# Performance work log

Measured on AMD Instinct MI355X. Metric: run time of the kernel, lower is better.

## Reference

```python
import jax, jax.numpy as jnp
from jax import lax
import numpy as np

D_MODEL = 1024
BATCH = 32
SEQ = 256
DEPTH = 2
DEC_BATCH = 8
DEC_SEQ = 4096
PAST_LEN = 512

GRID_W = 64
D_A = 512
CONV_A = 31
D_B = 512
CONV_B = 3
N_HEADS = 8
HEAD_DIM = 64
D_C = N_HEADS * HEAD_DIM
WIN_ROWS = 8
WIN_COLS = 16
Q_BLOCK_COLS = 16
K_BLOCK_COLS = 32
N_COL_BLOCKS = GRID_W // Q_BLOCK_COLS
D_FF = 2816
N_MOD = 9
N_IN = 2 * D_A + 3 * D_B + 3 * D_C + 3 * D_MODEL
CTX_Q_BLOCK = 128
EPS = 1e-6
NEG_INF = -1e30


def _rms(x, g):
    xf = x.astype(jnp.float32)
    y = xf * lax.rsqrt(jnp.mean(jnp.square(xf), axis=-1, keepdims=True) + EPS)
    return (y * g.astype(jnp.float32)).astype(x.dtype)


def _layer_norm(x, g, b):
    xf = x.astype(jnp.float32)
    mu = jnp.mean(xf, axis=-1, keepdims=True)
    xc = xf - mu
    y = xc * lax.rsqrt(jnp.mean(jnp.square(xc), axis=-1, keepdims=True) + EPS)
    return (y * g.astype(jnp.float32) + b.astype(jnp.float32)).astype(x.dtype)


def _swiglu(u, w_gate, w_up, w_down):
    return (jax.nn.silu(u @ w_gate) * (u @ w_up)) @ w_down


def _modulation(cvec, w_ada, b_ada):
    m = (jax.nn.silu(cvec) @ w_ada + b_ada).reshape(cvec.shape[0], N_MOD, D_MODEL)
    return [m[:, i][:, None, :] for i in range(N_MOD)]


def _dwconv(x, w, b=None):
    k = w.shape[0]
    y = lax.conv_general_dilated(
        x, w[:, None, :].astype(x.dtype), window_strides=(1,),
        padding=[(k // 2, k // 2)], dimension_numbers=('NWC', 'WIO', 'NWC'),
        feature_group_count=x.shape[-1])
    return y if b is None else y + b


def _project(u, w_in):
    sizes = [D_A, D_A, D_B, D_B, D_B, D_C, D_C, D_C, D_MODEL, D_MODEL]
    idx = [int(i) for i in np.cumsum(sizes)]
    return jnp.split(u @ w_in, idx, axis=-1)


def _heads(t):
    return t.reshape(*t.shape[:-1], N_HEADS, HEAD_DIM)


def _context_attention(q, k, v):
    b, t = q.shape[:2]
    scale = HEAD_DIM ** -0.5
    qb = q.reshape(b, t // CTX_Q_BLOCK, CTX_Q_BLOCK, N_HEADS, HEAD_DIM).transpose(1, 0, 2, 3, 4)

    def block(qi):
        s = jnp.einsum('bqhd,bkhd->bhqk', qi, k).astype(jnp.float32) * scale
        p = jax.nn.softmax(s, axis=-1).astype(v.dtype)
        return jnp.einsum('bhqk,bkhd->bqhd', p, v)

    o = lax.map(block, qb)
    return o.transpose(1, 0, 2, 3, 4).reshape(b, t, D_C)


def _neighbourhood_attention(q, k, v, k_ctx, v_ctx, rpb):
    b, t = q.shape[:2]
    rows = t // GRID_W
    kr = min(WIN_ROWS, rows)
    n_loc = kr * K_BLOCK_COLS
    scale = HEAD_DIM ** -0.5
    qg = q.reshape(b, rows, N_COL_BLOCKS, Q_BLOCK_COLS, N_HEADS, HEAD_DIM)
    kg = k.reshape(b, rows, GRID_W, N_HEADS, HEAD_DIM)
    vg = v.reshape(b, rows, GRID_W, N_HEADS, HEAD_DIM)
    q_cols = np.arange(GRID_W).reshape(N_COL_BLOCKS, Q_BLOCK_COLS)
    win_start = np.clip(q_cols - WIN_COLS // 2, 0, GRID_W - WIN_COLS)
    blk_start = np.clip(np.arange(N_COL_BLOCKS) * Q_BLOCK_COLS - WIN_COLS // 2, 0, GRID_W - K_BLOCK_COLS)
    k_cols = blk_start[:, None] + np.arange(K_BLOCK_COLS)
    kc = k_cols[:, None, :]
    col_valid = (kc >= win_start[..., None]) & (kc < win_start[..., None] + WIN_COLS)
    mask = jnp.asarray(np.broadcast_to(col_valid[:, :, None, :],
                                       (N_COL_BLOCKS, Q_BLOCK_COLS, kr, K_BLOCK_COLS))
                       .reshape(N_COL_BLOCKS, Q_BLOCK_COLS, n_loc))
    dc = np.clip(kc - q_cols[..., None], -(WIN_COLS - 1), WIN_COLS - 1) + WIN_COLS - 1
    col_bias = rpb[:, :, dc]

    def row(r):
        rs = jnp.clip(r - kr // 2, 0, rows - kr)
        k_rows = lax.dynamic_slice_in_dim(kg, rs, kr, axis=1)
        v_rows = lax.dynamic_slice_in_dim(vg, rs, kr, axis=1)
        k_loc = jnp.take(k_rows, k_cols, axis=2).transpose(0, 2, 1, 3, 4, 5).reshape(
            b, N_COL_BLOCKS, n_loc, N_HEADS, HEAD_DIM)
        v_loc = jnp.take(v_rows, k_cols, axis=2).transpose(0, 2, 1, 3, 4, 5).reshape(
            b, N_COL_BLOCKS, n_loc, N_HEADS, HEAD_DIM)
        dr = rs + jnp.arange(kr) - r + WIN_ROWS - 1
        bias = jnp.take(col_bias, dr, axis=1).transpose(0, 2, 3, 1, 4).reshape(
            N_HEADS, N_COL_BLOCKS, Q_BLOCK_COLS, n_loc)
        qr = lax.dynamic_index_in_dim(qg, r, axis=1, keepdims=False)
        s_loc = jnp.einsum('bjqhd,bjkhd->bhjqk', qr, k_loc).astype(jnp.float32) * scale \
            + bias.astype(jnp.float32)
        s_loc = jnp.where(mask, s_loc, NEG_INF)
        s_ctx = jnp.einsum('bjqhd,bphd->bhjqp', qr, k_ctx).astype(jnp.float32) * scale
        p = jax.nn.softmax(jnp.concatenate([s_loc, s_ctx], axis=-1), axis=-1).astype(v.dtype)
        o = jnp.einsum('bhjqk,bjkhd->bjqhd', p[..., :n_loc], v_loc) \
            + jnp.einsum('bhjqp,bphd->bjqhd', p[..., n_loc:], v_ctx)
        return o.reshape(b, GRID_W, N_HEADS, HEAD_DIM)

    o = lax.map(row, jnp.arange(rows))
    return o.transpose(1, 0, 2, 3, 4).reshape(b, t, D_C)


def _layer(x, mods, p, ctx_kv):
    sh1, sc1, g1, sh2, sc2, g2, sh3, sc3, g3 = mods
    u = _rms(x, p['g_ff1']) * (1 + sc1) + sh1
    x = x + 0.5 * g1 * _swiglu(u, p['w_ff1_gate'], p['w_ff1_up'], p['w_ff1_down'])

    u = _rms(x, p['g_mix']) * (1 + sc2) + sh2
    a_val, a_gate, b_g, c_g, h_b, q, k, v, ga, gb, gc = _project(u, p['w_in'])
    ha = _dwconv(a_val * jax.nn.sigmoid(a_gate), p['conv_a_w'], p['conv_a_b'])
    ya = jax.nn.silu(_layer_norm(ha, p['ln_a_g'], p['ln_a_b'])) @ p['w_a_out']
    yb = (b_g * _dwconv(c_g * h_b, p['conv_b_w'])) @ p['w_b_out']
    q = _rms(_heads(q), p['q_norm_g'])
    k = _rms(_heads(k), p['k_norm_g'])
    v = _heads(v)
    if ctx_kv is None:
        o = _context_attention(q, k, v)
        new_kv = (k, v)
    else:
        o = _neighbourhood_attention(q, k, v, ctx_kv[0], ctx_kv[1], p['rpb'])
        new_kv = None
    yc = o @ p['w_c_out']
    m = jax.nn.sigmoid(ga) * ya + jax.nn.sigmoid(gb) * yb + jax.nn.sigmoid(gc) * yc
    x = x + g2 * (m @ p['w_merge'])

    u = _rms(x, p['g_ff2']) * (1 + sc3) + sh3
    x = x + 0.5 * g3 * _swiglu(u, p['w_ff2_gate'], p['w_ff2_up'], p['w_ff2_down'])
    return x, new_kv


def setup_inputs(seed: int = 0) -> dict:
    key = jax.random.key(seed)
    ks = jax.random.split(key, 32)
    f32 = jnp.float32

    def nrm(k, shape, scale):
        return jax.random.normal(k, shape, f32) * scale

    L, D = DEPTH, D_MODEL
    return {
        "x_prompt": nrm(ks[0], (BATCH, SEQ, D), 1.0),
        "x_sample": nrm(ks[1], (DEC_BATCH, DEC_SEQ, D), 1.0),
        "cache_k": nrm(ks[2], (DEC_BATCH, DEPTH, PAST_LEN, N_HEADS, HEAD_DIM), 1.0),
        "cache_v": nrm(ks[3], (DEC_BATCH, DEPTH, PAST_LEN, N_HEADS, HEAD_DIM), 1.0),
        "c": nrm(ks[4], (DEC_BATCH, D), 1.0),
        "c_ctx": nrm(ks[5], (D,), 1.0),
        "w_ada": nrm(ks[6], (L, D, N_MOD * D), 0.5 * D ** -0.5),
        "b_ada": nrm(ks[7], (L, N_MOD * D), 0.02),
        "g_ff1": 1.0 + nrm(ks[8], (L, D), 0.02),
        "w_ff1_gate": nrm(ks[9], (L, D, D_FF), D ** -0.5),
        "w_ff1_up": nrm(ks[10], (L, D, D_FF), D ** -0.5),
        "w_ff1_down": nrm(ks[11], (L, D_FF, D), D_FF ** -0.5),
        "g_mix": 1.0 + nrm(ks[12], (L, D), 0.02),
        "w_in": nrm(ks[13], (L, D, N_IN), D ** -0.5),
        "conv_a_w": nrm(ks[14], (L, CONV_A, D_A), CONV_A ** -0.5),
        "conv_a_b": nrm(ks[15], (L, D_A), 0.02),
        "ln_a_g": 1.0 + nrm(ks[16], (L, D_A), 0.02),
        "ln_a_b": nrm(ks[17], (L, D_A), 0.02),
        "w_a_out": nrm(ks[18], (L, D_A, D), D_A ** -0.5),
        "conv_b_w": nrm(ks[19], (L, CONV_B, D_B), CONV_B ** -0.5),
        "w_b_out": nrm(ks[20], (L, D_B, D), D_B ** -0.5),
        "q_norm_g": 1.0 + nrm(ks[21], (L, HEAD_DIM), 0.02),
        "k_norm_g": 1.0 + nrm(ks[22], (L, HEAD_DIM), 0.02),
        "rpb": nrm(ks[23], (L, N_HEADS, 2 * WIN_ROWS - 1, 2 * WIN_COLS - 1), 0.1),
        "w_c_out": nrm(ks[24], (L, D_C, D), D_C ** -0.5),
        "w_merge": nrm(ks[25], (L, D, D), D ** -0.5),
        "g_ff2": 1.0 + nrm(ks[26], (L, D), 0.02),
        "w_ff2_gate": nrm(ks[27], (L, D, D_FF), D ** -0.5),
        "w_ff2_up": nrm(ks[28], (L, D, D_FF), D ** -0.5),
        "w_ff2_down": nrm(ks[29], (L, D_FF, D), D_FF ** -0.5),
    }


def reference(x_prompt, x_sample, cache_k, cache_v, c, c_ctx, w_ada, b_ada,
              g_ff1, w_ff1_gate, w_ff1_up, w_ff1_down, g_mix, w_in,
              conv_a_w, conv_a_b, ln_a_g, ln_a_b, w_a_out, conv_b_w, w_b_out,
              q_norm_g, k_norm_g, rpb, w_c_out, w_merge,
              g_ff2, w_ff2_gate, w_ff2_up, w_ff2_down):
    h_ctx = x_prompt
    h_lat = x_sample
    new_ks = []
    new_vs = []
    for l in range(DEPTH):
        p = {
            'g_ff1': g_ff1[l], 'w_ff1_gate': w_ff1_gate[l], 'w_ff1_up': w_ff1_up[l],
            'w_ff1_down': w_ff1_down[l], 'g_mix': g_mix[l], 'w_in': w_in[l],
            'conv_a_w': conv_a_w[l], 'conv_a_b': conv_a_b[l], 'ln_a_g': ln_a_g[l],
            'ln_a_b': ln_a_b[l], 'w_a_out': w_a_out[l], 'conv_b_w': conv_b_w[l],
            'w_b_out': w_b_out[l], 'q_norm_g': q_norm_g[l], 'k_norm_g': k_norm_g[l],
            'rpb': rpb[l], 'w_c_out': w_c_out[l], 'w_merge': w_merge[l],
            'g_ff2': g_ff2[l], 'w_ff2_gate': w_ff2_gate[l], 'w_ff2_up': w_ff2_up[l],
            'w_ff2_down': w_ff2_down[l],
        }
        mods_ctx = _modulation(c_ctx[None, :], w_ada[l], b_ada[l])
        mods_lat = _modulation(c, w_ada[l], b_ada[l])
        h_ctx, kv = _layer(h_ctx, mods_ctx, p, None)
        new_ks.append(kv[0])
        new_vs.append(kv[1])
        h_lat, _ = _layer(h_lat, mods_lat, p, (cache_k[:, l], cache_v[:, l]))
    new_k = jnp.stack(new_ks, axis=1)
    new_v = jnp.stack(new_vs, axis=1)
    return (h_ctx, h_lat, new_k, new_v)
```

## Files before the change

kernel.hip:

```cpp
#include <hip/hip_runtime.h>
#include <hip/hip_cooperative_groups.h>
#include <cstdio>
#include <cstdint>
namespace cg = cooperative_groups;

#define LAS __attribute__((address_space(3)))
typedef unsigned short bf16_t;
typedef short bf16x8 __attribute__((ext_vector_type(8)));
typedef short s16x4 __attribute__((ext_vector_type(4)));
typedef float f32x4 __attribute__((ext_vector_type(4)));
typedef unsigned u32x4 __attribute__((ext_vector_type(4)));
typedef unsigned u32x2 __attribute__((ext_vector_type(2)));

constexpr int DM = 1024, NCTX = 8192, NLAT = 32768, MTOK = NCTX + NLAT;
constexpr int DFF = 2816, NIN = 7168, NMODV = 9, MODW = 9 * 1024;
constexpr int NWAVES = 8, NTHR = 512;
constexpr float EPS = 1e-6f;

constexpr size_t MiB = 1u << 20;
constexpr size_t WS_MODS = 1 * MiB;
constexpr size_t WS_W = 2 * MiB;
constexpr size_t W_GU1 = WS_W, W_D1 = W_GU1 + 11 * MiB, W_IN = W_D1 + 11 * MiB / 2, W_B = W_IN + 14 * MiB, W_C = W_B + MiB, W_A = W_C + MiB,
                 W_M = W_A + MiB, W_GU2 = W_M + 2 * MiB, W_D2 = W_GU2 + 11 * MiB;
constexpr size_t WS_U = 54 * MiB, WS_H = 134 * MiB;
// ... 330 lines not shown
                    mw[m][bj] = (u32x4){0u, 0u, 0u, 0u};
                    if (u.seg != 0) mw[m][bj] = *(const u32x4*)(Mo + off);
                }
            __builtin_amdgcn_sched_barrier(0);
#pragma unroll
            for (int m = 0; m < 4; ++m)
#pragma unroll
                for (int bj = 0; bj < 2; ++bj) {
                    const size_t off = (size_t)(row0 + ai * HALF + m * 16) * DM + col0 + bj * HALF;
                    const u32x4 g4 = gw[m][bj], m4 = mw[m][bj];
                    f32x4 h0, h1;
                    h0[0] = bflo(g4.x) * acc[ai][bj][m][0][0] + bflo(m4.x); h0[1] = bfhi(g4.x) * acc[ai][bj][m][0][1] + bfhi(m4.x);
                    h0[2] = bflo(g4.y) * acc[ai][bj][m][0][2] + bflo(m4.y); h0[3] = bfhi(g4.y) * acc[ai][bj][m][0][3] + bfhi(m4.y);
                    h1[0] = bflo(g4.z) * acc[ai][bj][m][1][0] + bflo(m4.z); h1[1] = bfhi(g4.z) * acc[ai][bj][m][1][1] + bfhi(m4.z);
                    h1[2] = bflo(g4.w) * acc[ai][bj][m][1][2] + bflo(m4.w); h1[3] = bfhi(g4.w) * acc[ai][bj][m][1][3] + bfhi(m4.w);
                    *(u32x4*)(Mo + off) = pack8(h0, h1);
                }
            __builtin_amdgcn_sched_barrier(0);
        }
    }
};
}

struct Args { const float* in[32]; };
__device__ __forceinline__ const float* inp(const Args& a, int i) { return a.in[i + opaque_zero()]; }

__device__ __forceinline__ void cvt_block(const float* W, int N, int K, int k0, int n0, bf16_t* WT, int dst_row0, float* scr, int lane) {
    const int kq = lane >> 3, n4 = (lane & 7) * 4;
    f32x4 v[8];
#pragma unroll
    for (int i = 0; i < 8; ++i) v[i] = *(const f32x4*)(W + (size_t)(k0 + kq + 8 * i) * N + n0 + n4);
#pragma unroll
    for (int i = 0; i < 8; ++i) { float* d = scr + (kq + 8 * i) * 33 + n4; d[0] = v[i][0]; d[1] = v[i][1]; d[2] = v[i][2]; d[3] = v[i][3]; }
    LDS_WAIT();
    const int c = lane & 7;
#pragma unroll
    for (int j = 0; j < 4; ++j) { const int n = (lane >> 3) + 8 * j; const float* s = scr + (8 * c) * 33 + n;
        u32x4 o; o.x = pk2(s[0 * 33], s[1 * 33]); o.y = pk2(s[2 * 33], s[3 * 33]); o.z = pk2(s[4 * 33], s[5 * 33]); o.w = pk2(s[6 * 33], s[7 * 33]);
        *(u32x4*)(WT + (size_t)(dst_row0 + n) * K + k0 + 8 * c) = o; }
    LDS_WAIT();
}
__device__ __forceinline__ int win_dst(int n) {
    if (n < 512) return 256 * (n >> 7) + (n & 127);
    if (n < 1024) { const int s = n - 512; return 256 * (s >> 7) + 128 + (s & 127); }
    if (n < 1536) return 2048 + (n - 1024);
    if (n < 2048) { const int s = n - 1536; return 1024 + 256 * (s >> 7) + (s & 127); }
    if (n < 2560) { const int s = n - 2048; return 1024 + 256 * (s >> 7) + 128 + (s & 127); }
    if (n < 3584) { const int base = n < 3072 ? 2560 : 3072; const int s = n - base, head = s >> 6, dim = s & 63;
        return base + 256 * (head >> 2) + 128 * (dim >> 5) + 32 * (head & 3) + (dim & 31); }
    return n;
}
__device__ __forceinline__ void convert_weights(const Args& a, int l, unsigned char* lds, int gw, int ngw, int wave, int lane) {
    float* scr = (float*)(lds + wave * 8448);
    unsigned char* ws = (unsigned char*)inp(a, 31);
    constexpr int I_GU = 16 * 88, I_D = 44 * 32, I_IN = 16 * 224, I_O = 8 * 32, I_M = 16 * 32;
    constexpr int NIT = 6 * I_GU + I_IN + 3 * I_O + I_M;
    static_assert(I_GU == I_D, "");
    for (int it = gw; it < NIT; it += ngw) {
        int r = it;
        if (r < 6 * I_GU) {
            const int which = r / I_GU; r -= which * I_GU;
            const int ff = which / 3, kind = which % 3;
            if (kind < 2) {
                const float* W = inp(a, (ff ? 27 : 9) + kind) + (size_t)l * DM * DFF;
                const int kb = r / 88, nb = r % 88, n0 = nb * 32;
                cvt_block(W, DFF, DM, kb * 64, n0, (bf16_t*)(ws + (ff ? W_GU2 : W_GU1)), 256 * (n0 >> 7) + 128 * kind + (n0 & 127), scr, lane);
            } else {
                const float* W = inp(a, ff ? 29 : 11) + (size_t)l * DFF * DM;
                const int kb = r / 32, nb = r % 32;
                cvt_block(W, DM, DFF, kb * 64, nb * 32, (bf16_t*)(ws + (ff ? W_D2 : W_D1)), nb * 32, scr, lane);
            }
            continue;
        }
        r -= 6 * I_GU;
        if (r < I_IN) { const int kb = r / 224, nb = r % 224; cvt_block(inp(a, 13) + (size_t)l * DM * NIN, NIN, DM, kb * 64, nb * 32, (bf16_t*)(ws + W_IN), win_dst(nb * 32), scr, lane); continue; }
        r -= I_IN;
        if (r < 3 * I_O) { const int which = r / I_O; r -= which * I_O; const int kb = r / 32, nb = r % 32;
            const float* W = inp(a, which == 0 ? 18 : (which == 1 ? 20 : 24)) + (size_t)l * 512 * DM;
            cvt_block(W, DM, 512, kb * 64, nb * 32, (bf16_t*)(ws + (which == 0 ? W_A : (which == 1 ? W_B : W_C))), nb * 32, scr, lane); continue; }
        r -= 3 * I_O;
        { const int kb = r / 32, nb = r % 32; cvt_block(inp(a, 25) + (size_t)l * DM * DM, DM, DM, kb * 64, nb * 32, (bf16_t*)(ws + W_M), nb * 32, scr, lane); }
    }
}

__device__ __forceinline__ void compute_mods(const Args& a, unsigned char* lds, int tid, int wave, int lane) {
    float* sT = (float*)lds;
    float* red = (float*)(lds + 49152);
    const float* c = inp(a, 4); const float* cctx = inp(a, 5);
    for (int k = tid; k < DM; k += NTHR) {
        sT[k * 12 + 0] = siluf_(cctx[k]);
#pragma unroll
        for (int v = 1; v < 9; ++v) sT[k * 12 + v] = siluf_(c[(v - 1) * DM + k]);
        sT[k * 12 + 9] = 0.f; sT[k * 12 + 10] = 0.f; sT[k * 12 + 11] = 0.f;
    }
    __syncthreads();
    float* mods = (float*)((unsigned char*)inp(a, 31) + WS_MODS);
    for (int unit = blockIdx.x; unit < 288; unit += gridDim.x) {
        const int l = unit / 144, cb = unit % 144, col = cb * 64 + lane;
        const float* W = inp(a, 6) + (size_t)l * DM * MODW + col;
        float acc[9];
#pragma unroll
        for (int v = 0; v < 9; ++v) acc[v] = 0.f;
#pragma unroll 32
        for (int kk = 0; kk < 128; ++kk) {
            const int k = wave * 128 + kk;
            const float w = W[(size_t)k * MODW];
            const f32x4 s0 = *(const f32x4*)(sT + k * 12), s1 = *(const f32x4*)(sT + k * 12 + 4), s2 = *(const f32x4*)(sT + k * 12 + 8);
            acc[0] += s0[0] * w; acc[1] += s0[1] * w; acc[2] += s0[2] * w; acc[3] += s0[3] * w;
            acc[4] += s1[0] * w; acc[5] += s1[1] * w; acc[6] += s1[2] * w; acc[7] += s1[3] * w; acc[8] += s2[0] * w;
        }
#pragma unroll
        for (int v = 0; v < 9; ++v) red[(wave * 9 + v) * 64 + lane] = acc[v];
        __syncthreads();
        for (int idx = tid; idx < 576; idx += NTHR) {
            const int v = idx >> 6, ln = idx & 63; float s = inp(a, 7)[(size_t)l * MODW + cb * 64 + ln];
#pragma unroll
            for (int w = 0; w < 8; ++w) s += red[(w * 9 + v) * 64 + ln];
            mods[((size_t)l * 9 + v) * MODW + cb * 64 + ln] = s;
        }
        __syncthreads();
    }
}

__device__ __forceinline__ void adaln_phase(const float* in0, const float* in1, const float* g, const float* modl, int ish, bf16_t* U, int gw, int ngw, int lane) {
    static_assert(MTOK % (2 * 256 * NWAVES) == 0, "row pairs");
    for (int row0 = gw; row0 < MTOK; row0 += 2 * ngw) {
        f32x4 x[2][4];
#pragma unroll
        for (int h = 0; h < 2; ++h) { const int row = min(row0 + h * ngw, MTOK - 1); const float* xr = (row < NCTX ? in0 : in1) + (size_t)row * DM;
#pragma unroll
            for (int j = 0; j < 4; ++j) x[h][j] = *(const f32x4*)(xr + 256 * j + 4 * lane); }
#pragma unroll
        for (int h = 0; h < 2; ++h) {
            const int row = row0 + h * ngw; if (row >= MTOK) break;
            const int v = row < NCTX ? 0 : 1 + ((row - NCTX) >> 12);
            const float* sh = modl + (size_t)v * MODW + ish * DM; const float* sc = sh + DM;
            float ss = 0.f;
#pragma unroll
            for (int j = 0; j < 4; ++j) ss += (x[h][j][0] * x[h][j][0] + x[h][j][1] * x[h][j][1]) + (x[h][j][2] * x[h][j][2] + x[h][j][3] * x[h][j][3]);
            const float rinv = __builtin_amdgcn_rsqf(wave_sum(ss) * (1.f / DM) + EPS);
#pragma unroll
            for (int j = 0; j < 4; ++j) {
                const int c = 256 * j + 4 * lane;
                const f32x4 gg = *(const f32x4*)(g + c), s1 = *(const f32x4*)(sc + c), s0 = *(const f32x4*)(sh + c);
                const f32x4 y = x[h][j] * rinv * gg * (s1 + 1.f) + s0;
                u32x2 w; w.x = pk2(y[0], y[1]); w.y = pk2(y[2], y[3]);
                *(u32x2*)(U + (size_t)row * DM + c) = w;
            }
        }
    }
}

namespace att {
constexpr int TK = 128, PITCH = 272, KS_OFF = 0, VS_OFF = TK * PITCH, RPB_OFF = 2 * TK * PITCH;
typedef short v4i16_t __attribute__((ext_vector_type(4)));
__device__ __forceinline__ s16x4 vtr(const LAS char* p) { return __builtin_bit_cast(s16x4, __builtin_amdgcn_ds_read_tr16_b64_v4i16((LAS v4i16_t*)p)); }

struct TileSrc { const bf16_t* k; const bf16_t* v; };

template <bool LOCAL>
__device__ __forceinline__ void tile_compute(const LAS char* ldsb, const bf16x8 (&qf)[2], f32x4 (&O)[4], float& mrun, float& lrun,
                                             int hl, int kbase, int koff, int fr, int fq, int lane, const float* rpbrow, const int (&dci)[8], unsigned vmask) {
    constexpr int NMT = LOCAL ? 2 : 4;
#define ATT_KEYOFF(mt) (kbase + (LOCAL ? koff : 0) + 16 * (mt))
    f32x4 s[NMT];
#pragma unroll
    for (int mt = 0; mt < NMT; ++mt) {
        s[mt] = (f32x4){0.f, 0.f, 0.f, 0.f};
#pragma unroll
        for (int ks = 0; ks < 2; ++ks) {
            const bf16x8 kf = *(const LAS bf16x8*)(ldsb + KS_OFF + (ATT_KEYOFF(mt) + fr) * PITCH + hl * 128 + ks * 64 + fq * 16);
            s[mt] = __builtin_amdgcn_mfma_f32_16x16x32_bf16(kf, qf[ks], s[mt], 0, 0, 0);
        }
    }
    constexpr float C1 = 0.125f * 1.4426950408889634f;
    float tmax = -1e30f;
    if (LOCAL) {
#pragma unroll
        for (int mt = 0; mt < NMT; ++mt)
#pragma unroll
            for (int j = 0; j < 4; ++j) {
                float v = __builtin_fmaf(s[mt][j], C1, rpbrow[dci[mt * 4 + j]]);
                if (!((vmask >> (mt * 4 + j)) & 1u)) v = -1e30f;
                s[mt][j] = v; tmax = fmaxf(tmax, v);
            }
    } else {
#pragma unroll
        for (int mt = 0; mt < NMT; ++mt)
#pragma unroll
            for (int j = 0; j < 4; ++j) tmax = fmaxf(tmax, s[mt][j]);
        tmax *= C1;
    }
    tmax = fmaxf(tmax, __shfl_xor(tmax, 16)); tmax = fmaxf(tmax, __shfl_xor(tmax, 32));
    const float mnew = fmaxf(mrun, tmax), alpha = __builtin_amdgcn_exp2f(mrun - mnew);
    float psum = 0.f;
#pragma unroll
    for (int mt = 0; mt < NMT; ++mt)
#pragma unroll
        for (int j = 0; j < 4; ++j) { const float p = __builtin_amdgcn_exp2f(LOCAL ? s[mt][j] - mnew : __builtin_fmaf(s[mt][j], C1, -mnew)); s[mt][j] = p; psum += p; }
    lrun = lrun * alpha + psum; mrun = mnew;
#pragma unroll
    for (int dt = 0; dt < 4; ++dt) O[dt] = O[dt] * alpha;
    const int g = lane >> 4, q = (lane & 15) >> 2, p4 = lane & 3;
#pragma unroll
    for (int kk = 0; kk < NMT / 2; ++kk) {
        bf16x8 pb;
        { const u32x4 w = pg8::pack8(s[2 * kk], s[2 * kk + 1]); pb = __builtin_bit_cast(bf16x8, w); }
#pragma unroll
        for (int dt = 0; dt < 4; ++dt) {
            const LAS char* vb = ldsb + VS_OFF + hl * 128 + 32 * dt + 8 * p4;
            const s16x4 v0 = vtr(vb + (ATT_KEYOFF(2 * kk) + 4 * g + q) * PITCH);
            const s16x4 v1 = vtr(vb + (ATT_KEYOFF(2 * kk + 1) + 4 * g + q) * PITCH);
            bf16x8 vf; vf[0] = v0[0]; vf[1] = v0[1]; vf[2] = v0[2]; vf[3] = v0[3]; vf[4] = v1[0]; vf[5] = v1[1]; vf[6] = v1[2]; vf[7] = v1[3];
            O[dt] = __builtin_amdgcn_mfma_f32_16x16x32_bf16(vf, pb, O[dt], 0, 0, 0);
        }
    }
#undef ATT_KEYOFF
}

template <bool LATENT>
__device__ __forceinline__ void unit(unsigned char* lds, bf16_t* QO, const bf16_t* Kb, const bf16_t* Vb, const bf16_t* CK, const bf16_t* CV, const float* rpb_l,
                                     int qrow0  , int keyrow0  , int hp, int r  ,
                                     int tid, int wave, int lane) {
    const LAS char* ldsb = (const LAS char*)(LAS unsigned char*)lds;
    const int hl = wave >> 2, J = wave & 3, fr = lane & 15, fq = lane >> 4;
    const int rs = LATENT ? min(max(r - 4, 0), 56) : 0;
    constexpr int NT = LATENT ? 8 : 2;
    int dci[8]; unsigned vmask = 0u; int koff = 0;
    if (LATENT) {
        const int qc = 16 * J + fr, wstart = min(max(qc - 8, 0), 48);
        koff = min(max(16 * J - 8, 0), 32);
#pragma unroll
        for (int mt = 0; mt < 2; ++mt)
#pragma unroll
            for (int j = 0; j < 4; ++j) { const int kc = koff + 16 * mt + 4 * fq + j;
                dci[mt * 4 + j] = min(max(kc - qc, -15), 15) + 15;
                if (kc >= wstart && kc < wstart + 16) vmask |= 1u << (mt * 4 + j); }
        float* tb = (float*)(lds + RPB_OFF);
        for (int i = tid; i < 2 * 15 * 32; i += NTHR) { const int h2 = i / 480, rem = i % 480, dr = rem >> 5, dc = rem & 31;
            tb[i] = dc < 31 ? rpb_l[((2 * hp + h2) * 15 + dr) * 31 + dc] * 1.4426950408889634f : 0.f; }
    } else {
#pragma unroll
        for (int i = 0; i < 8; ++i) dci[i] = 0;
    }
    bf16x8 qf[2];
    { const bf16_t* qp = QO + (size_t)(qrow0 + 16 * J + fr) * 512 + (2 * hp + hl) * 64 + 8 * fq;
      qf[0] = *(const bf16x8*)qp; qf[1] = *(const bf16x8*)(qp + 32); }
    f32x4 O[4], OB[4];
#pragma unroll
    for (int dt = 0; dt < 4; ++dt) { O[dt] = (f32x4){0.f, 0.f, 0.f, 0.f}; OB[dt] = (f32x4){0.f, 0.f, 0.f, 0.f}; }
    float mrun = -1e30f, lrun = 0.f, mrunB = -1e30f, lrunB = 0.f;
    const int key0 = tid >> 4, part = tid & 15;
    u32x4 kA[4], vA[4], kB[4], vB[4];
    auto tsrc = [&](int t) -> TileSrc {
        TileSrc s;
        if (LATENT) {
            if (t < 4) { s.k = CK + (size_t)(t * TK) * 512 + hp * 128; s.v = CV + (size_t)(t * TK) * 512 + hp * 128; }
            else { const size_t ro = (size_t)(keyrow0 + (rs + 2 * (t - 4)) * 64) * 512 + hp * 128; s.k = Kb + ro; s.v = Vb + ro; }
        } else { const size_t ro = (size_t)(keyrow0 + t * TK) * 512 + hp * 128; s.k = Kb + ro; s.v = Vb + ro; }
        return s;
    };
#define ATT_GLOAD(KR, VR, t) do { const TileSrc s_ = tsrc(t); _Pragma("unroll") for (int i = 0; i < 4; ++i) { const size_t o = (size_t)(key0 + 32 * i) * 512 + part * 8; \
        KR[i] = *(const u32x4*)(s_.k + o); VR[i] = *(const u32x4*)(s_.v + o); } } while (0)
#define ATT_BAR() do { asm volatile("s_waitcnt lgkmcnt(0)" ::: "memory"); __builtin_amdgcn_s_barrier(); asm volatile("" ::: "memory"); } while (0)
#define ATT_LSTORE(KR, VR) do { _Pragma("unroll") for (int i = 0; i < 4; ++i) { const int lo = (key0 + 32 * i) * PITCH + part * 16; \
        *(u32x4*)(lds + KS_OFF + lo) = KR[i]; *(u32x4*)(lds + VS_OFF + lo) = VR[i]; } } while (0)
#define ATT_COMPUTE(t) do { if (LATENT && (t) >= 4) { const int dr = (rs + 2 * ((t) - 4)) - r + 7; \
            const float* rpbrow = (const float*)(lds + RPB_OFF) + (hl * 15 + dr) * 32; \
            tile_compute<true>(ldsb, qf, O, mrun, lrun, hl, 0, koff, fr, fq, lane, rpbrow, dci, vmask); \
            tile_compute<true>(ldsb, qf, OB, mrunB, lrunB, hl, 64, koff, fr, fq, lane, rpbrow + 32, dci, vmask); \
        } else { tile_compute<false>(ldsb, qf, O, mrun, lrun, hl, 0, 0, fr, fq, lane, nullptr, dci, 0u); \
                 tile_compute<false>(ldsb, qf, OB, mrunB, lrunB, hl, 64, 0, fr, fq, lane, nullptr, dci, 0u); } } while (0)
    ATT_GLOAD(kA, vA, 0); ATT_GLOAD(kB, vB, 1);
    for (int t = 0; t < NT; t += 2) {
        ATT_BAR();
        ATT_LSTORE(kA, vA);
        ATT_BAR();
        if (t + 2 < NT) ATT_GLOAD(kA, vA, t + 2);
        ATT_COMPUTE(t);
        ATT_BAR();
        ATT_LSTORE(kB, vB);
        ATT_BAR();
        if (t + 3 < NT) ATT_GLOAD(kB, vB, t + 3);
        ATT_COMPUTE(t + 1);
    }
#undef ATT_GLOAD
#undef ATT_BAR
#undef ATT_LSTORE
#undef ATT_COMPUTE
    { const float mm = fmaxf(mrun, mrunB), aA = __builtin_amdgcn_exp2f(mrun - mm), aB = __builtin_amdgcn_exp2f(mrunB - mm);
      lrun = lrun * aA + lrunB * aB;
#pragma unroll
      for (int dt = 0; dt < 4; ++dt) O[dt] = O[dt] * aA + OB[dt] * aB; }
    lrun += __shfl_xor(lrun, 16); lrun += __shfl_xor(lrun, 32);
    const float linv = 1.f / lrun;
    bf16_t* op = QO + (size_t)(qrow0 + 16 * J + fr) * 512 + (2 * hp + hl) * 64 + 4 * fq;
#pragma unroll
    for (int dt = 0; dt < 4; ++dt) { u32x2 w; w.x = cvt_pk_bf16(O[dt][0] * linv, O[dt][1] * linv); w.y = cvt_pk_bf16(O[dt][2] * linv, O[dt][3] * linv); *(u32x2*)(op + 16 * dt) = w; }
    __syncthreads();
}
}

__device__ __forceinline__ void conva_unit(unsigned char* lds, const bf16_t* GLU, bf16_t* AOUT, const float* cw, const float* cb, const float* lg, const float* lb,
                                           int rowbase, int len, int t0, int tid, int wave, int lane) {
    bf16_t* in_s = (bf16_t*)lds;
    float* hs = (float*)(lds + 62 * 512 * 2);
    for (int idx = tid; idx < 62 * 64; idx += NTHR) {
        const int i = idx >> 6, ch = idx & 63, p = t0 - 15 + i;
        u32x4 v = (u32x4){0u, 0u, 0u, 0u};
        if (p >= 0 && p < len) v = *(const u32x4*)(GLU + (size_t)(rowbase + p) * 512 + ch * 8);
        *(u32x4*)(in_s + i * 512 + ch * 8) = v;
    }
    float w[31];
#pragma unroll
    for (int j = 0; j < 31; ++j) w[j] = cw[j * 512 + tid];
    const float bias = cb[tid];
    __syncthreads();
    float col[62];
#pragma unroll
    for (int i = 0; i < 62; ++i) col[i] = __uint_as_float((unsigned)in_s[i * 512 + tid] << 16);
#pragma unroll
    for (int tt = 0; tt < 32; ++tt) {
        float acc = bias;
#pragma unroll
        for (int j = 0; j < 31; ++j) acc += col[tt + j] * w[j];
        hs[tt * 512 + tid] = acc;
    }
    __syncthreads();
#pragma unroll
    for (int q = 0; q < 4; ++q) {
        const int tt = wave * 4 + q;
        const f32x4 a = *(const f32x4*)(hs + tt * 512 + lane * 8), b = *(const f32x4*)(hs + tt * 512 + lane * 8 + 4);
        const float mean = wave_sum((a[0] + a[1]) + (a[2] + a[3]) + (b[0] + b[1]) + (b[2] + b[3])) * (1.f / 512.f);
        const f32x4 da = a - mean, db = b - mean;
        const float var = wave_sum((da[0] * da[0] + da[1] * da[1]) + (da[2] * da[2] + da[3] * da[3]) + (db[0] * db[0] + db[1] * db[1]) + (db[2] * db[2] + db[3] * db[3])) * (1.f / 512.f);
        const float rstd = __builtin_amdgcn_rsqf(var + EPS);
        const f32x4 g0 = *(const f32x4*)(lg + lane * 8), g1 = *(const f32x4*)(lg + lane * 8 + 4), b0 = *(const f32x4*)(lb + lane * 8), b1 = *(const f32x4*)(lb + lane * 8 + 4);
        f32x4 y0 = da * rstd * g0 + b0, y1 = db * rstd * g1 + b1;
#pragma unroll
        for (int j = 0; j < 4; ++j) { y0[j] = siluf_(y0[j]); y1[j] = siluf_(y1[j]); }
        *(u32x4*)(AOUT + (size_t)(rowbase + t0 + tt) * 512 + lane * 8) = pg8::pack8(y0, y1);
    }
    __syncthreads();
}

__device__ __forceinline__ f32x4 cb_lo(u32x4 v) { return (f32x4){bflo(v.x), bfhi(v.x), bflo(v.y), bfhi(v.y)}; }
__device__ __forceinline__ f32x4 cb_hi(u32x4 v) { return (f32x4){bflo(v.z), bfhi(v.z), bflo(v.w), bfhi(v.w)}; }
__device__ __forceinline__ void convb_phase(bf16_t* BG, const bf16_t* CH, const float* w3, int gtid, int nthreads) {
    const u32x4 z = (u32x4){0u, 0u, 0u, 0u};
    for (int idx = gtid; idx < (MTOK / 2) * 64; idx += nthreads) {
        const int row = (idx >> 6) * 2, ch = idx & 63;
        int pos, len; if (row < NCTX) { pos = row & 255; len = 256; } else { pos = (row - NCTX) & 4095; len = 4096; }
        const bf16_t* cp = CH + (size_t)row * 512 + ch * 8; bf16_t* bp = BG + (size_t)row * 512 + ch * 8;
        const u32x4 c1 = *(const u32x4*)cp, c2 = *(const u32x4*)(cp + 512);
        const u32x4 c0 = pos > 0 ? *(const u32x4*)(cp - 512) : z;
        const u32x4 c3 = pos + 2 < len ? *(const u32x4*)(cp + 1024) : z;
        const u32x4 b0 = *(const u32x4*)bp, b1 = *(const u32x4*)(bp + 512);
        f32x4 wa[3], wb[3];
#pragma unroll
        for (int j = 0; j < 3; ++j) { wa[j] = *(const f32x4*)(w3 + j * 512 + ch * 8); wb[j] = *(const f32x4*)(w3 + j * 512 + ch * 8 + 4); }
        const f32x4 y0a = cb_lo(b0) * (cb_lo(c0) * wa[0] + cb_lo(c1) * wa[1] + cb_lo(c2) * wa[2]), y0b = cb_hi(b0) * (cb_hi(c0) * wb[0] + cb_hi(c1) * wb[1] + cb_hi(c2) * wb[2]);
        const f32x4 y1a = cb_lo(b1) * (cb_lo(c1) * wa[0] + cb_lo(c2) * wa[1] + cb_lo(c3) * wa[2]), y1b = cb_hi(b1) * (cb_hi(c1) * wb[0] + cb_hi(c2) * wb[1] + cb_hi(c3) * wb[2]);
        *(u32x4*)bp = pg8::pack8(y0a, y0b); *(u32x4*)(bp + 512) = pg8::pack8(y1a, y1b);
    }
}

#define XB_TMO      128
#define XB_XCNT(j)  (256  + 64 * (j))
#define XB_XSUB(j)  (1280 + 64 * (j))
#define XB_XGEN(j)  (2304 + 64 * (j))
#define XB_TOP      3328
#define XB_TOPGEN   3392
#define XCD_BAR_WORDS 3456
#define XB_SPIN_CAP (1u << 18)

__device__ __forceinline__ unsigned xb_ld(unsigned* p)              { return __hip_atomic_load(p, __ATOMIC_RELAXED, __HIP_MEMORY_SCOPE_AGENT); }
__device__ __forceinline__ unsigned xb_add(unsigned* p, unsigned v) { return __hip_atomic_fetch_add(p, v, __ATOMIC_RELAXED, __HIP_MEMORY_SCOPE_AGENT); }
__device__ __forceinline__ unsigned xb_xcc_id() { return (unsigned)__builtin_amdgcn_s_getreg((3 << 11) | 20) & 0xFu; }
#define XB_SPIN(cond, bar) do { unsigned _sp = 0; while (cond) { __builtin_amdgcn_s_sleep(1); \
    if ((++_sp & 255u) == 0u) { if (xb_ld(&(bar)[XB_TMO])) break; if (_sp > XB_SPIN_CAP) { atomicAdd(&(bar)[XB_TMO], 1u); break; } } } } while (0)

struct XcdBarrier {
    unsigned* bar; unsigned x;
    volatile LAS unsigned* st;
};

__device__ __forceinline__ XcdBarrier xcd_barrier_post(unsigned* bar, volatile LAS unsigned* st) {
    XcdBarrier b; b.bar = bar; b.x = xb_xcc_id(); b.st = st;
    if (threadIdx.x == 0) (void)xb_add(&bar[XB_XCNT(b.x)], 1u);
    return b;
}
__device__ __forceinline__ void xcd_barrier_complete(unsigned* bar, unsigned x, unsigned& nloc, unsigned& nx) {
    const unsigned G = gridDim.x * gridDim.y * gridDim.z;
    unsigned sum, cnt, mine, sp = 0u;
    for (;;) {
        sum = 0u; cnt = 0u; mine = 0u;
#pragma unroll
        for (unsigned j = 0; j < 16; ++j) { const unsigned c = xb_ld(&bar[XB_XCNT(j)]); sum += c; cnt += (c > 0u) ? 1u : 0u; mine = (j == x) ? c : mine; }
        if (sum == G) break;
        __builtin_amdgcn_s_sleep(1);
        if ((++sp & 255u) == 0u) { if (xb_ld(&bar[XB_TMO])) break; if (sp > XB_SPIN_CAP) { atomicAdd(&bar[XB_TMO], 1u); break; } }
    }
    nloc = mine > 0u ? mine : 1u; nx = cnt > 0u ? cnt : 1u;
}

__device__ __forceinline__ void xcd_barrier(const XcdBarrier& b) {
    asm volatile("s_waitcnt vmcnt(0)" ::: "memory");
    __syncthreads();
    if (threadIdx.x == 0) {
        unsigned* bar = b.bar;
        __builtin_amdgcn_s_waitcnt(0);
        unsigned nloc = b.st[0], nx = b.st[1];
        if (nloc == 0u) { xcd_barrier_complete(bar, b.x, nloc, nx); b.st[0] = nloc; b.st[1] = nx; }
        const unsigned old = xb_add(&bar[XB_XSUB(b.x)], 1u);
        const unsigned gen = old / nloc;
        if (old + 1u == (gen + 1u) * nloc) {
            __builtin_amdgcn_fence(__ATOMIC_RELEASE, "agent");
            asm volatile("s_waitcnt vmcnt(0)" ::: "memory");
            const unsigned og = xb_add(&bar[XB_TOP], 1u);
            const unsigned tg = og / nx;
            if (og + 1u == (tg + 1u) * nx) xb_add(&bar[XB_TOPGEN], 1u);
            else XB_SPIN(xb_ld(&bar[XB_TOPGEN]) == tg, bar);
            __builtin_amdgcn_fence(__ATOMIC_ACQUIRE, "agent");
            xb_add(&bar[XB_XGEN(b.x)], 1u);
            asm volatile("s_waitcnt vmcnt(0)" ::: "memory");
        } else {
            XB_SPIN(xb_ld(&bar[XB_XGEN(b.x)]) == gen, bar);
            __builtin_amdgcn_fence(__ATOMIC_ACQUIRE, "agent");
            asm volatile("s_waitcnt vmcnt(0)" ::: "memory");
        }
    }
    __syncthreads();
}


#ifndef PHASE_MASK
#define PHASE_MASK 0xFFFFF
#endif
#define PH_ON(n) ((PHASE_MASK >> (n)) & 1)
#ifndef LAST_PHASE
#define LAST_PHASE 99
#endif
#define PHX(n) if (l * 12 + (n) <= LAST_PHASE)

__global__ void __launch_bounds__(NTHR, 2) fwd_megakernel(Args a) {
    extern __shared__ __attribute__((aligned(16))) unsigned char lds[];
    cg::grid_group grid = cg::this_grid();
    const int G = gridDim.x, bx = blockIdx.x;
    PG8_LAS unsigned char* ldsg = (PG8_LAS unsigned char*)lds;
    grid.sync();
    volatile LAS unsigned* bst = (volatile LAS unsigned*)((LAS unsigned char*)lds + LDS_BYTES - 64);
    if (threadIdx.x < 16) bst[threadIdx.x] = 0u;
    __syncthreads();
    (void)xcd_barrier_post((unsigned*)inp(a, 31), bst);
#define GSYNC() do { XcdBarrier b_; b_.bar = (unsigned*)inp(a, 31); b_.x = xb_xcc_id(); b_.st = (volatile LAS unsigned*)((LAS unsigned char*)lds + LDS_BYTES - 64); xcd_barrier(b_); } while (0)
#define TIDS const int tid = threadIdx.x + opaque_vzero(), lane = tid & 63, wave = __builtin_amdgcn_readfirstlane(tid >> 6); \
             const int gw = bx * NWAVES + wave, ngw = G * NWAVES, gtid = bx * NTHR + tid, nthreads = G * NTHR; (void)gw; (void)ngw; (void)gtid; (void)nthreads; (void)lane;
#define BASES const int z_ = opaque_zero(); unsigned char* ws = (unsigned char*)inp(a, 31); float* out = (float*)inp(a, 30); const int lp = l + z_; const int bxp = bx + z_, Gp = G + z_; (void)bxp; (void)Gp; \
              const float* modl = (const float*)(ws + WS_MODS) + (size_t)lp * 9 * MODW; (void)modl; (void)out;

    {
        TIDS
#if PH_ON(0)
        compute_mods(a, lds, tid, wave, lane);
#endif
        unsigned char* ws = (unsigned char*)inp(a, 31);
        bf16_t* CK = (bf16_t*)(ws + WS_CK); bf16_t* CV = (bf16_t*)(ws + WS_CV);
        for (int i = gtid; i < 2 * 524288; i += nthreads) {
            const int which = i >= 524288; const int j = which ? i - 524288 : i;
            const float* src = inp(a, which ? 3 : 2) + (size_t)j * 8; bf16_t* dst = (which ? CV : CK) + (size_t)j * 8;
            const f32x4 x0 = *(const f32x4*)src, x1 = *(const f32x4*)(src + 4);
            u32x4 w; w.x = pk2(x0[0], x0[1]); w.y = pk2(x0[2], x0[3]); w.z = pk2(x1[0], x1[1]); w.w = pk2(x1[2], x1[3]);
            *(u32x4*)dst = w;
        }
    }
    GSYNC();

    for (int l = 0; l < 2; ++l) {
        PHX(1) {
            TIDS BASES
#if PH_ON(1)
            convert_weights(a, lp, lds, gw, ngw, wave, lane);
#endif
#if PH_ON(2)
            const float* xin0 = lp == 0 ? inp(a, 0) : out;
            const float* xin1 = lp == 0 ? inp(a, 1) - (size_t)NCTX * DM : out;
            adaln_phase(xin0, xin1, inp(a, 8) + lp * DM, modl, 0, (bf16_t*)(ws + WS_U), gw, ngw, lane);
#endif
        }
        GSYNC();
#if PH_ON(3)
        PHX(2) { BASES
          pg8::Gemm g{(const bf16_t*)(ws + WS_U), (const bf16_t*)(ws + W_GU1), 0, 0, MTOK, 2 * DFF, DM}; pg8::Order S; S.init(MTOK, 2 * DFF, Gp, bxp, 1);
          pg8::EpiSwiGLU E{(bf16_t*)(ws + WS_H)}; pg8::gemm_phase<pg8::EpiSwiGLU, true, true>(ldsg, g, S, E); }
#endif
        GSYNC();
#if PH_ON(4)
        PHX(3) { BASES
          const float* xin0 = lp == 0 ? inp(a, 0) : out;
          const float* xin1 = lp == 0 ? inp(a, 1) - (size_t)NCTX * DM : out;
          pg8::Gemm g{(const bf16_t*)(ws + WS_H), (const bf16_t*)(ws + W_D1), 0, 0, MTOK, DM, DFF}; pg8::Order S; S.init(MTOK, DM, Gp, bxp, 1);
          pg8::EpiResid E{xin0, xin1, out, modl + 2 * DM, 0.5f}; pg8::gemm_phase<pg8::EpiResid, true, true>(ldsg, g, S, E); }
#endif
        GSYNC();
#if PH_ON(14)
        PHX(4) { TIDS BASES
          adaln_phase(out, out, inp(a, 12) + lp * DM, modl, 3, (bf16_t*)(ws + WS_U), gw, ngw, lane); }
#endif
        GSYNC();
#if PH_ON(5)
        PHX(5) { BASES
          float* newk = out + (size_t)MTOK * DM; float* newv = newk + (size_t)32 * 2 * 256 * 512;
          pg8::Gemm g{(const bf16_t*)(ws + WS_U), (const bf16_t*)(ws + W_IN), 0, 0, MTOK, 4096, DM}; pg8::Order S; S.init(MTOK, 4096, Gp, bxp, 1);
          pg8::EpiWin E{(bf16_t*)(ws + WS_GLU), (bf16_t*)(ws + WS_CH), (bf16_t*)(ws + WS_BG), (bf16_t*)(ws + WS_Q), (bf16_t*)(ws + WS_K), (bf16_t*)(ws + WS_V),
                        inp(a, 21) + lp * 64, inp(a, 22) + lp * 64, newk, newv, lp};
          pg8::gemm_phase<pg8::EpiWin, true, true>(ldsg, g, S, E); }
#endif
        GSYNC();
        PHX(6) {
            TIDS BASES
            bf16_t* Q = (bf16_t*)(ws + WS_Q); const bf16_t* Kb = (const bf16_t*)(ws + WS_K); const bf16_t* Vb = (const bf16_t*)(ws + WS_V);
#if PH_ON(11)
            {
            const bf16_t* CK = (const bf16_t*)(ws + WS_CK); const bf16_t* CV = (const bf16_t*)(ws + WS_CV);
            const float* rpb_l = inp(a, 23) + (size_t)lp * 8 * 15 * 31;
            for (int u = bxp; u < 2048; u += Gp) {
                const int b = u >> 8, hp = (u >> 6) & 3, r = u & 63;
                const size_t co = (size_t)((b * 2 + lp) * 512) * 512;
                att::unit<true>(lds, Q, Kb, Vb, CK + co, CV + co, rpb_l, NCTX + b * 4096 + r * 64, NCTX + b * 4096, hp, r, tid, wave, lane);
            }
            for (int u = bxp; u < 512; u += Gp) {
                const int b = u >> 4, hp = (u >> 2) & 3, qb = u & 3;
                att::unit<false>(lds, Q, Kb, Vb, nullptr, nullptr, nullptr, b * 256 + qb * 64, b * 256, hp, 0, tid, wave, lane);
            }
            }
#endif
#if PH_ON(12)
            {
            const float* cw = inp(a, 14) + (size_t)lp * 31 * 512; const float* cb = inp(a, 15) + lp * 512; const float* lg = inp(a, 16) + lp * 512; const float* lb = inp(a, 17) + lp * 512;
            for (int u = bxp; u < 1280; u += Gp) {
                int rowbase, len, t0;
                if (u < 256) { rowbase = (u >> 3) * 256; len = 256; t0 = (u & 7) * 32; }
                else { const int v = u - 256; rowbase = NCTX + (v >> 7) * 4096; len = 4096; t0 = (v & 127) * 32; }
                conva_unit(lds, (const bf16_t*)(ws + WS_GLU), (bf16_t*)(ws + WS_AOUT), cw, cb, lg, lb, rowbase, len, t0, tid, wave, lane);
            }
            }
#endif
#if PH_ON(13)
            convb_phase((bf16_t*)(ws + WS_BG), (const bf16_t*)(ws + WS_CH), inp(a, 19) + (size_t)lp * 3 * 512, gtid, nthreads);
#endif
        }
        GSYNC();
#if PH_ON(6)
        PHX(7) { BASES
          const bf16_t* Wg = (const bf16_t*)(ws + W_IN) + (size_t)4096 * DM;
          pg8::Gemm g{(const bf16_t*)(ws + WS_U), Wg, 0, 0, MTOK, 3072, DM}; pg8::Order S; S.init(MTOK, 3072, Gp, bxp, 1);
          pg8::EpiGates E{(bf16_t*)(ws + WS_GS)}; pg8::gemm_phase<pg8::EpiGates, true, true>(ldsg, g, S, E); }
#endif
        GSYNC();
#if PH_ON(7)
        PHX(8) { BASES
          pg8::Gemm g{(const bf16_t*)(ws + WS_BG), (const bf16_t*)(ws + W_B), BR_STRIDE, WO_STRIDE, MTOK, DM, 512}; pg8::Order S; S.init(MTOK, DM, Gp, bxp, 3);
          pg8::EpiM E{(const bf16_t*)(ws + WS_GS), (bf16_t*)(ws + WS_U)}; pg8::gemm_phase<pg8::EpiM, true, true>(ldsg, g, S, E); }
#endif
        GSYNC();
#if PH_ON(8)
        PHX(9) { BASES
          pg8::Gemm g{(const bf16_t*)(ws + WS_U), (const bf16_t*)(ws + W_M), 0, 0, MTOK, DM, DM}; pg8::Order S; S.init(MTOK, DM, Gp, bxp, 1);
          pg8::EpiResid E{out, out, out, modl + 5 * DM, 1.0f}; pg8::gemm_phase<pg8::EpiResid, true, true>(ldsg, g, S, E); }
#endif
        GSYNC();
#if PH_ON(14)
        PHX(10) { TIDS BASES
          adaln_phase(out, out, inp(a, 26) + lp * DM, modl, 6, (bf16_t*)(ws + WS_U), gw, ngw, lane); }
#endif
        GSYNC();
#if PH_ON(9)
        PHX(11) { BASES
          pg8::Gemm g{(const bf16_t*)(ws + WS_U), (const bf16_t*)(ws + W_GU2), 0, 0, MTOK, 2 * DFF, DM}; pg8::Order S; S.init(MTOK, 2 * DFF, Gp, bxp, 1);
          pg8::EpiSwiGLU E{(bf16_t*)(ws + WS_H)}; pg8::gemm_phase<pg8::EpiSwiGLU, true, true>(ldsg, g, S, E); }
#endif
        GSYNC();
#if PH_ON(10)
        PHX(12) { BASES
          pg8::Gemm g{(const bf16_t*)(ws + WS_H), (const bf16_t*)(ws + W_D2), 0, 0, MTOK, DM, DFF}; pg8::Order S; S.init(MTOK, DM, Gp, bxp, 1);
          pg8::EpiResid E{out, out, out, modl + 8 * DM, 0.5f}; pg8::gemm_phase<pg8::EpiResid, true, true>(ldsg, g, S, E); }
#endif
        if (l == 0) GSYNC();
    }
}

extern "C" void kernel_launch(void* const* d_in, const int* in_sizes, int n_in, void* d_out, int out_size, void* d_ws, size_t ws_size, hipStream_t stream) {
    static int grid = 0;
    if (grid == 0) {
        if (n_in != 30 || ws_size < WS_END) { fprintf(stderr, "kernel_launch: unexpected inputs (n_in %d, ws %zu)\n", n_in, ws_size); grid = -1; return; }
        int dev = 0, cus = 0, per_cu = 0;
        hipGetDevice(&dev);
        hipDeviceGetAttribute(&cus, hipDeviceAttributeMultiprocessorCount, dev);
        hipFuncSetAttribute((const void*)fwd_megakernel, hipFuncAttributeMaxDynamicSharedMemorySize, LDS_BYTES);
        hipOccupancyMaxActiveBlocksPerMultiprocessor(&per_cu, (const void*)fwd_megakernel, NTHR, LDS_BYTES);
        if (per_cu < 1) per_cu = 1;
        (void)hipGetLastError();
        grid = cus;
        if (grid > 256) grid = 256;
    }
    if (grid < 0) return;
    Args a{};
    for (int i = 0; i < 30; ++i) a.in[i] = (const float*)d_in[i];
    a.in[30] = (const float*)d_out; a.in[31] = (const float*)d_ws;
    (void)hipMemsetAsync(d_ws, 0, 16384, stream);
    void* args[] = {&a};
    hipError_t e = hipLaunchCooperativeKernel((const void*)fwd_megakernel, dim3(grid), dim3(NTHR), args, LDS_BYTES, stream);
    if (e != hipSuccess) fprintf(stderr, "cooperative launch failed: %s (grid %d)\n", hipGetErrorString(e), grid);
}
```

Before: 5.610 ms.

## Split attention block into independent half-workgroups with LDS counter barriers

```diff
diff --git a/kernel.hip b/kernel.hip
--- a/kernel.hip
+++ b/kernel.hip
@@ -506,7 +506,8 @@
 }
 
 namespace att {
-constexpr int TK = 128, PITCH = 272, KS_OFF = 0, VS_OFF = TK * PITCH, RPB_OFF = 2 * TK * PITCH;
+constexpr int TK = 128, PITCH = 144, KS_OFF = 0, VS_OFF = TK * PITCH, RPB_OFF = 2 * TK * PITCH, CNT_OFF = RPB_OFF + 15 * 32 * 4, HALF_BYTES = 39936;
+static_assert(CNT_OFF + 64 <= HALF_BYTES, "attention LDS map");
 typedef short v4i16_t __attribute__((ext_vector_type(4)));
 __device__ __forceinline__ s16x4 vtr(const LAS char* p) { return __builtin_bit_cast(s16x4, __builtin_amdgcn_ds_read_tr16_b64_v4i16((LAS v4i16_t*)p)); }
 
@@ -572,12 +573,22 @@
 #undef ATT_KEYOFF
 }
 
+__device__ __forceinline__ void hbar(unsigned char* hl_lds, unsigned& target, int lane) {
+    asm volatile("s_waitcnt lgkmcnt(0)" ::: "memory");
+    target += 4u;
+    volatile LAS unsigned* cnt = (volatile LAS unsigned*)(LAS unsigned char*)(hl_lds + CNT_OFF);
+    if (lane == 0) (void)__hip_atomic_fetch_add((LAS unsigned*)(LAS unsigned char*)(hl_lds + CNT_OFF), 1u, __ATOMIC_RELAXED, __HIP_MEMORY_SCOPE_WORKGROUP);
+    while ((int)(*cnt - target) < 0) __builtin_amdgcn_s_sleep(0);
+    asm volatile("" ::: "memory");
+}
+
 template <bool LATENT>
-__device__ __forceinline__ void unit(unsigned char* lds, bf16_t* QO, const bf16_t* Kb, const bf16_t* Vb, const bf16_t* CK, const bf16_t* CV, const float* rpb_l,
-                                     int qrow0  , int keyrow0  , int hp, int r  ,
-                                     int tid, int wave, int lane) {
-    const LAS char* ldsb = (const LAS char*)(LAS unsigned char*)lds;
-    const int hl = wave >> 2, J = wave & 3, fr = lane & 15, fq = lane >> 4;
+__device__ __forceinline__ void unit(unsigned char* hlds, unsigned& btarget, bf16_t* QO, const bf16_t* Kb, const bf16_t* Vb, const bf16_t* CK, const bf16_t* CV, const float* rpb_l,
+                                     int qrow0  , int keyrow0  , int head, int r  ,
+                                     int ht, int J, int lane) {
+    unsigned char* lds = hlds;
+    const LAS char* ldsb = (const LAS char*)(LAS unsigned char*)hlds;
+    const int fr = lane & 15, fq = lane >> 4;
     const int rs = LATENT ? min(max(r - 4, 0), 56) : 0;
     constexpr int NT = LATENT ? 8 : 2;
     int dci[8]; unsigned vmask = 0u; int koff = 0;
@@ -591,40 +602,39 @@
                 dci[mt * 4 + j] = min(max(kc - qc, -15), 15) + 15;
                 if (kc >= wstart && kc < wstart + 16) vmask |= 1u << (mt * 4 + j); }
         float* tb = (float*)(lds + RPB_OFF);
-        for (int i = tid; i < 2 * 15 * 32; i += NTHR) { const int h2 = i / 480, rem = i % 480, dr = rem >> 5, dc = rem & 31;
-            tb[i] = dc < 31 ? rpb_l[((2 * hp + h2) * 15 + dr) * 31 + dc] * 1.4426950408889634f : 0.f; }
+        for (int i = ht; i < 15 * 32; i += 256) { const int dr = i >> 5, dc = i & 31; tb[i] = dc < 31 ? rpb_l[(head * 15 + dr) * 31 + dc] * 1.4426950408889634f : 0.f; }
     } else {
 #pragma unroll
         for (int i = 0; i < 8; ++i) dci[i] = 0;
     }
     bf16x8 qf[2];
-    { const bf16_t* qp = QO + (size_t)(qrow0 + 16 * J + fr) * 512 + (2 * hp + hl) * 64 + 8 * fq;
+    { const bf16_t* qp = QO + (size_t)(qrow0 + 16 * J + fr) * 512 + head * 64 + 8 * fq;
       qf[0] = *(const bf16x8*)qp; qf[1] = *(const bf16x8*)(qp + 32); }
     f32x4 O[4], OB[4];
 #pragma unroll
     for (int dt = 0; dt < 4; ++dt) { O[dt] = (f32x4){0.f, 0.f, 0.f, 0.f}; OB[dt] = (f32x4){0.f, 0.f, 0.f, 0.f}; }
     float mrun = -1e30f, lrun = 0.f, mrunB = -1e30f, lrunB = 0.f;
-    const int key0 = tid >> 4, part = tid & 15;
+    const int key0 = ht >> 3, part = ht & 7;
     u32x4 kA[4], vA[4], kB[4], vB[4];
     auto tsrc = [&](int t) -> TileSrc {
         TileSrc s;
         if (LATENT) {
-            if (t < 4) { s.k = CK + (size_t)(t * TK) * 512 + hp * 128; s.v = CV + (size_t)(t * TK) * 512 + hp * 128; }
-            else { const size_t ro = (size_t)(keyrow0 + (rs + 2 * (t - 4)) * 64) * 512 + hp * 128; s.k = Kb + ro; s.v = Vb + ro; }
-        } else { const size_t ro = (size_t)(keyrow0 + t * TK) * 512 + hp * 128; s.k = Kb + ro; s.v = Vb + ro; }
+            if (t < 4) { s.k = CK + (size_t)(t * TK) * 512 + head * 64; s.v = CV + (size_t)(t * TK) * 512 + head * 64; }
+            else { const size_t ro = (size_t)(keyrow0 + (rs + 2 * (t - 4)) * 64) * 512 + head * 64; s.k = Kb + ro; s.v = Vb + ro; }
+        } else { const size_t ro = (size_t)(keyrow0 + t * TK) * 512 + head * 64; s.k = Kb + ro; s.v = Vb + ro; }
         return s;
     };
 #define ATT_GLOAD(KR, VR, t) do { const TileSrc s_ = tsrc(t); _Pragma("unroll") for (int i = 0; i < 4; ++i) { const size_t o = (size_t)(key0 + 32 * i) * 512 + part * 8; \
         KR[i] = *(const u32x4*)(s_.k + o); VR[i] = *(const u32x4*)(s_.v + o); } } while (0)
-#define ATT_BAR() do { asm volatile("s_waitcnt lgkmcnt(0)" ::: "memory"); __builtin_amdgcn_s_barrier(); asm volatile("" ::: "memory"); } while (0)
+#define ATT_BAR() hbar(hlds, btarget, lane)
 #define ATT_LSTORE(KR, VR) do { _Pragma("unroll") for (int i = 0; i < 4; ++i) { const int lo = (key0 + 32 * i) * PITCH + part * 16; \
         *(u32x4*)(lds + KS_OFF + lo) = KR[i]; *(u32x4*)(lds + VS_OFF + lo) = VR[i]; } } while (0)
 #define ATT_COMPUTE(t) do { if (LATENT && (t) >= 4) { const int dr = (rs + 2 * ((t) - 4)) - r + 7; \
-            const float* rpbrow = (const float*)(lds + RPB_OFF) + (hl * 15 + dr) * 32; \
-            tile_compute<true>(ldsb, qf, O, mrun, lrun, hl, 0, koff, fr, fq, lane, rpbrow, dci, vmask); \
-            tile_compute<true>(ldsb, qf, OB, mrunB, lrunB, hl, 64, koff, fr, fq, lane, rpbrow + 32, dci, vmask); \
-        } else { tile_compute<false>(ldsb, qf, O, mrun, lrun, hl, 0, 0, fr, fq, lane, nullptr, dci, 0u); \
-                 tile_compute<false>(ldsb, qf, OB, mrunB, lrunB, hl, 64, 0, fr, fq, lane, nullptr, dci, 0u); } } while (0)
+            const float* rpbrow = (const float*)(lds + RPB_OFF) + dr * 32; \
+            tile_compute<true>(ldsb, qf, O, mrun, lrun, 0, 0, koff, fr, fq, lane, rpbrow, dci, vmask); \
+            tile_compute<true>(ldsb, qf, OB, mrunB, lrunB, 0, 64, koff, fr, fq, lane, rpbrow + 32, dci, vmask); \
+        } else { tile_compute<false>(ldsb, qf, O, mrun, lrun, 0, 0, 0, fr, fq, lane, nullptr, dci, 0u); \
+                 tile_compute<false>(ldsb, qf, OB, mrunB, lrunB, 0, 64, 0, fr, fq, lane, nullptr, dci, 0u); } } while (0)
     ATT_GLOAD(kA, vA, 0); ATT_GLOAD(kB, vB, 1);
     for (int t = 0; t < NT; t += 2) {
         ATT_BAR();
@@ -648,10 +658,10 @@
       for (int dt = 0; dt < 4; ++dt) O[dt] = O[dt] * aA + OB[dt] * aB; }
     lrun += __shfl_xor(lrun, 16); lrun += __shfl_xor(lrun, 32);
     const float linv = 1.f / lrun;
-    bf16_t* op = QO + (size_t)(qrow0 + 16 * J + fr) * 512 + (2 * hp + hl) * 64 + 4 * fq;
+    bf16_t* op = QO + (size_t)(qrow0 + 16 * J + fr) * 512 + head * 64 + 4 * fq;
 #pragma unroll
     for (int dt = 0; dt < 4; ++dt) { u32x2 w; w.x = cvt_pk_bf16(O[dt][0] * linv, O[dt][1] * linv); w.y = cvt_pk_bf16(O[dt][2] * linv, O[dt][3] * linv); *(u32x2*)(op + 16 * dt) = w; }
-    __syncthreads();
+    hbar(hlds, btarget, lane);
 }
 }
 
@@ -878,14 +888,23 @@
             {
             const bf16_t* CK = (const bf16_t*)(ws + WS_CK); const bf16_t* CV = (const bf16_t*)(ws + WS_CV);
             const float* rpb_l = inp(a, 23) + (size_t)lp * 8 * 15 * 31;
-            for (int u = bxp; u < 2048; u += Gp) {
-                const int b = u >> 8, hp = (u >> 6) & 3, r = u & 63;
-                const size_t co = (size_t)((b * 2 + lp) * 512) * 512;
-                att::unit<true>(lds, Q, Kb, Vb, CK + co, CV + co, rpb_l, NCTX + b * 4096 + r * 64, NCTX + b * 4096, hp, r, tid, wave, lane);
-            }
-            for (int u = bxp; u < 512; u += Gp) {
-                const int b = u >> 4, hp = (u >> 2) & 3, qb = u & 3;
-                att::unit<false>(lds, Q, Kb, Vb, nullptr, nullptr, nullptr, b * 256 + qb * 64, b * 256, hp, 0, tid, wave, lane);
+            {
+                const int half = wave >> 2, ht = tid & 255, J = wave & 3;
+                unsigned char* hlds = lds + half * att::HALF_BYTES;
+                if (ht == 0) *(volatile LAS unsigned*)(LAS unsigned char*)(hlds + att::CNT_OFF) = 0u;
+                __syncthreads();
+                unsigned btarget = 0u;
+                const int hw = bxp * 2 + half, nhw = Gp * 2;
+                for (int u = hw; u < 4096; u += nhw) {
+                    const int b = u >> 9, head = (u >> 6) & 7, r = u & 63;
+                    const size_t co = (size_t)((b * 2 + lp) * 512) * 512;
+                    att::unit<true>(hlds, btarget, Q, Kb, Vb, CK + co, CV + co, rpb_l, NCTX + b * 4096 + r * 64, NCTX + b * 4096, head, r, ht, J, lane);
+                }
+                for (int u = hw; u < 1024; u += nhw) {
+                    const int b = u >> 5, head = (u >> 2) & 7, qb = u & 3;
+                    att::unit<false>(hlds, btarget, Q, Kb, Vb, nullptr, nullptr, nullptr, b * 256 + qb * 64, b * 256, head, 0, ht, J, lane);
+                }
+                __syncthreads();
             }
             }
 #endif
```

Measured after the change: 5.594 ms. Within noise of the previous version (-0.3%).
